# Performance work log

Hardware: AMD Instinct MI355X
Metric: run time of the kernel (lower is better)

Reference implementation:

```python
"""Hybrid YOCO-style decoder trunk (causal).

Layers 0..N_A-1: dilated sliding-window attention (LongNet mixture of dilations) + ConvFFN.
After the last such layer one shared K/V is projected from the residual stream.
Layers N_A..DEPTH-1: differential attention (Diff-Transformer) reading the shared K/V + ConvFFN.
Every sub-layer uses sandwich RMSNorm; one T5 relative-position bias table is shared by all layers.
Input x: (BATCH, SEQ, D_MODEL) float32. Output: (BATCH, SEQ, D_MODEL).
"""
import math
import jax, jax.numpy as jnp
from jax import lax

D_MODEL = 1024
BATCH = 8
SEQ = 4096
DEPTH = 2

N_A_LAYERS = (DEPTH + 1) // 2
N_B_LAYERS = DEPTH - N_A_LAYERS
HEAD_DIM = 64
N_HEADS = D_MODEL // (2 * HEAD_DIM)
DIL_GROUPS = ((128, 1), (512, 4), (2048, 16))
N_GROUPS = len(DIL_GROUPS)
ATTN_BLOCK = 128
DIFF_V_DIM = 2 * HEAD_DIM
D_FF = ((8 * D_MODEL // 3 + 127) // 128) * 128
CONV_WIDTH = 3
NUM_BUCKETS = 32
MAX_DISTANCE = 2048
RMS_EPS = 1e-6
SUBLN_EPS = 1e-5


def rms_norm(x, g, eps=RMS_EPS):
    xf = x.astype(jnp.float32)
    y = xf * lax.rsqrt(jnp.mean(xf * xf, axis=-1, keepdims=True) + eps)
    return (y * g.astype(jnp.float32)).astype(x.dtype)


def rel_bias(table, dist):
    n = jnp.maximum(dist, 0)
    max_exact = NUM_BUCKETS // 2
    nf = jnp.maximum(n, 1).astype(jnp.float32)
    large = max_exact + (jnp.log(nf / max_exact) / math.log(MAX_DISTANCE / max_exact)
                         * (NUM_BUCKETS - max_exact)).astype(jnp.int32)
    large = jnp.minimum(large, NUM_BUCKETS - 1)
    bucket = jnp.where(n < max_exact, n, large)
    return jnp.take(table, bucket, axis=1).astype(jnp.float32)


def dilated_group_attention(q, k, v, table, window, dilation):
    b, s, h, dh = q.shape
    r = dilation
    n = s // r
    wu = window // dilation
    nb = -(-n // ATTN_BLOCK)
    n_p = nb * ATTN_BLOCK

    def to_blocks(t):
        t = t.reshape(b, n, r, h, dh)
        t = jnp.pad(t, ((0, 0), (0, n_p - n), (0, 0), (0, 0), (0, 0)))
        return t.reshape(b, nb, ATTN_BLOCK, r, h, dh)

    def with_prev(t):
        prev = jnp.pad(t, ((0, 0), (1, 0), (0, 0), (0, 0), (0, 0), (0, 0)))[:, :-1]
        return jnp.concatenate([prev, t], axis=2)

    qb = to_blocks(q)
    kc = with_prev(to_blocks(k))
    vc = with_prev(to_blocks(v))

    qi = jnp.arange(ATTN_BLOCK)[:, None]
    ki = jnp.arange(2 * ATTN_BLOCK)[None, :]
    dist_u = qi + ATTN_BLOCK - ki
    band = (dist_u >= 0) & (dist_u <= wu)
    has_prev = (jnp.arange(nb)[:, None, None] > 0) | (ki[None] >= ATTN_BLOCK)
    mask = band[None] & has_prev
    bias = rel_bias(table, dist_u * r)

    logits = jnp.einsum('bnqrhd,bnkrhd->bnrhqk', qb, kc,
                        preferred_element_type=jnp.float32) * (dh ** -0.5) + bias[None, None, None]
    logits = jnp.where(mask[None, :, None, None], logits, -jnp.inf)
    m = jnp.max(logits, axis=-1, keepdims=True)
    p = jnp.exp(logits - m)
    den = jnp.sum(p, axis=-1, keepdims=True)
    o = jnp.einsum('bnrhqk,bnkrhd->bnqrhd', p / den, vc.astype(jnp.float32))
    lse = (m + jnp.log(den))[..., 0]

    o = o.reshape(b, n_p, r, h, dh)[:, :n].reshape(b, s, h, dh)
    lse = lse.transpose(0, 1, 4, 2, 3).reshape(b, n_p, r, h)[:, :n].reshape(b, s, h)
    return o, lse


def dilated_mixer(x, w_in, w_out, table):
    b, s, _ = x.shape
    proj = (x @ w_in).reshape(b, s, N_GROUPS, 3, N_HEADS, HEAD_DIM)
    outs, lses = [], []
    for g, (window, dil) in enumerate(DIL_GROUPS):
        o, lse = dilated_group_attention(proj[:, :, g, 0], proj[:, :, g, 1], proj[:, :, g, 2],
                                         table, window, dil)
        outs.append(o)
        lses.append(lse)
    alpha = jax.nn.softmax(jnp.stack(lses, axis=-1), axis=-1)
    o = jnp.einsum('gbshd,bshg->bshd', jnp.stack(outs), alpha)
    return o.reshape(b, s, N_HEADS * HEAD_DIM).astype(x.dtype) @ w_out


def diff_mixer(x, k_sh, v_sh, w_q, lq1, lk1, lq2, lk2, subln_g, w_out, table, lambda_init):
    b, s, _ = x.shape
    q = (x @ w_q).reshape(b, s, N_HEADS, 2, HEAD_DIM)
    f32 = jnp.float32
    lam = (jnp.exp(jnp.sum(lq1.astype(f32) * lk1.astype(f32)))
           - jnp.exp(jnp.sum(lq2.astype(f32) * lk2.astype(f32))) + lambda_init)
    nq = s // ATTN_BLOCK
    qb = q.reshape(b, nq, ATTN_BLOCK, N_HEADS, 2, HEAD_DIM).transpose(1, 0, 2, 3, 4, 5)
    kpos = jnp.arange(s)
    scale = HEAD_DIM ** -0.5

    def block(args):
        i, qblk = args
        qpos = i * ATTN_BLOCK + jnp.arange(ATTN_BLOCK)
        dist = qpos[:, None] - kpos[None, :]
        bias = rel_bias(table, dist)
        logits = jnp.einsum('bqhcd,bkhcd->bhcqk', qblk, k_sh,
                            preferred_element_type=f32) * scale + bias[None, :, None]
        logits = jnp.where(dist >= 0, logits, -jnp.inf)
        p = jax.nn.softmax(logits, axis=-1)
        a = p[:, :, 0] - lam * p[:, :, 1]
        return jnp.einsum('bhqk,bkhe->bqhe', a, v_sh.astype(f32))

    o = lax.map(block, (jnp.arange(nq), qb))
    o = o.transpose(1, 0, 2, 3, 4).reshape(b, s, N_HEADS, DIFF_V_DIM)
    o = rms_norm(o, subln_g, SUBLN_EPS) * (1.0 - lambda_init)
    return o.reshape(b, s, N_HEADS * DIFF_V_DIM).astype(x.dtype) @ w_out


def conv_ffn(x, w_up, conv_w, conv_b, w_down):
    s = x.shape[1]
    u = x @ w_up
    up = jnp.pad(u, ((0, 0), (CONV_WIDTH - 1, 0), (0, 0)))
    c = conv_b
    for j in range(CONV_WIDTH):
        c = c + conv_w[j] * up[:, j:j + s]
    gate, val = jnp.split(c, 2, axis=-1)
    return (jax.nn.gelu(gate, approximate=False) * val) @ w_down


def setup_inputs(seed: int = 0) -> dict:
    key = jax.random.key(seed)
    ks = jax.random.split(key, 20)
    f32 = jnp.float32
    D = D_MODEL
    qkv_a = N_GROUPS * 3 * N_HEADS * HEAD_DIM
    a_width = N_HEADS * HEAD_DIM
    qk_b = N_HEADS * 2 * HEAD_DIM
    v_b = N_HEADS * DIFF_V_DIM
    nrm = lambda k, shp: jax.random.normal(k, shp, f32)
    return {
        'x': nrm(ks[0], (BATCH, SEQ, D)),
        'rel_bias_table': 0.2 * nrm(ks[1], (N_HEADS, NUM_BUCKETS)),
        'norm_g': 1.0 + 0.05 * nrm(ks[2], (DEPTH, 4, D)),
        'w_in_a': nrm(ks[3], (N_A_LAYERS, D, qkv_a)) * D ** -0.5,
        'w_out_a': nrm(ks[4], (N_A_LAYERS, a_width, D)) * a_width ** -0.5,
        'kv_norm_g': 1.0 + 0.05 * nrm(ks[5], (D,)),
        'w_k_shared': nrm(ks[6], (D, qk_b)) * D ** -0.5,
        'w_v_shared': nrm(ks[7], (D, v_b)) * D ** -0.5,
        'w_q_b': nrm(ks[8], (N_B_LAYERS, D, qk_b)) * D ** -0.5,
        'lam_q1': 0.1 * nrm(ks[9], (N_B_LAYERS, HEAD_DIM)),
        'lam_k1': 0.1 * nrm(ks[10], (N_B_LAYERS, HEAD_DIM)),
        'lam_q2': 0.1 * nrm(ks[11], (N_B_LAYERS, HEAD_DIM)),
        'lam_k2': 0.1 * nrm(ks[12], (N_B_LAYERS, HEAD_DIM)),
        'subln_g': 1.0 + 0.05 * nrm(ks[13], (N_B_LAYERS, DIFF_V_DIM)),
        'w_out_b': nrm(ks[14], (N_B_LAYERS, v_b, D)) * v_b ** -0.5,
        'w_up': nrm(ks[15], (DEPTH, D, 2 * D_FF)) * D ** -0.5,
        'conv_w': nrm(ks[16], (DEPTH, CONV_WIDTH, 2 * D_FF)) * CONV_WIDTH ** -0.5,
        'conv_b': 0.02 * nrm(ks[17], (DEPTH, 2 * D_FF)),
        'w_down': nrm(ks[18], (DEPTH, D_FF, D)) * D_FF ** -0.5,
    }


def reference(x, rel_bias_table, norm_g, w_in_a, w_out_a, kv_norm_g, w_k_shared, w_v_shared,
              w_q_b, lam_q1, lam_k1, lam_q2, lam_k2, subln_g, w_out_b, w_up, conv_w, conv_b,
              w_down):
    b, s, _ = x.shape
    h = x
    k_shared = None
    v_shared = None
    for layer in range(DEPTH):
        g = norm_g[layer]
        if layer < N_A_LAYERS:
            mix = dilated_mixer(rms_norm(h, g[0]), w_in_a[layer], w_out_a[layer], rel_bias_table)
        else:
            j = layer - N_A_LAYERS
            lambda_init = 0.8 - 0.6 * math.exp(-0.3 * layer)
            mix = diff_mixer(rms_norm(h, g[0]), k_shared, v_shared, w_q_b[j],
                             lam_q1[j], lam_k1[j], lam_q2[j], lam_k2[j], subln_g[j],
                             w_out_b[j], rel_bias_table, lambda_init)
        h = h + rms_norm(mix, g[1])
        ff = conv_ffn(rms_norm(h, g[2]), w_up[layer], conv_w[layer], conv_b[layer], w_down[layer])
        h = h + rms_norm(ff, g[3])
        if layer == N_A_LAYERS - 1:
            kv_src = rms_norm(h, kv_norm_g)
            k_shared = (kv_src @ w_k_shared).reshape(b, s, N_HEADS, 2, HEAD_DIM)
            v_shared = (kv_src @ w_v_shared).reshape(b, s, N_HEADS, DIFF_V_DIM)
    return h
```

## Files before the change

### kernel.hip

```cpp
#include <hip/hip_runtime.h>
#include <hip/hip_cooperative_groups.h>
#include <cstdio>
#include <cstdint>
namespace pg8 {
#define PG8_LAS __attribute__((address_space(3)))
typedef unsigned short bf16_t;
typedef short bf16x8 __attribute__((ext_vector_type(8)));
typedef float f32x4 __attribute__((ext_vector_type(4)));
typedef unsigned u32x4 __attribute__((ext_vector_type(4)));
constexpr int BM = 256, BK = 64, HALF = 128, HTB = HALF * BK * 2  , STAGE_BYTES = 8 * HTB, NXCD = 8, WGM = 8;

__host__ __device__ __forceinline__ int lds_byte(int r, int c) { const int st = (r >> 4) * 2 + (c >> 5), rr = r & 15, cc = c & 31, ob = rr * 64 + cc * 2; return st * 1024 + (ob ^ (((ob >> 9) & 1) << 5)); }
__host__ __device__ __forceinline__ void stage_rc(int b, int& R, int& C) { const int st = b / 1024, sb = b % 1024, swz = sb ^ (((sb >> 9) & 1) << 5); R = (st >> 1) * 16 + swz / 64; C = (st & 1) * 32 + (swz % 64) / 2; }
__host__ __device__ __forceinline__ int perm32(int rho) { const int n = rho >> 4, i = rho & 15; return 8 * (i >> 2) + 4 * n + (i & 3); }

struct Unit { int pm, pn; };
struct Gemm { const bf16_t* A; const bf16_t* Bt; int M, N, K; };

struct StaticOrder {
    int nM, nN, nwg, G, c;
    __host__ __device__ void init(int M, int N, int G_, int c_) { nM = M / BM; nN = N / BM; nwg = nM * nN; G = G_; c = c_; }
    __host__ __device__ bool next(int i, Unit& u) const {
        const long L = (long)i * G + c; if (L >= nwg) return false;
        int wgid = (int)L; { const int q = nwg / NXCD, r = nwg % NXCD, xcd = wgid % NXCD, off = wgid / NXCD; wgid = (xcd < r ? xcd * (q + 1) : r * (q + 1) + (xcd - r) * q) + off; }
// ... 176 lines not shown
constexpr float LOG2E = 1.4426950408889634f;
constexpr float C2 = 0.125f * LOG2E;
constexpr float RMS_EPS = 1e-6f, SUBLN_EPS = 1e-5f;
constexpr float LAMBDA_INIT = 0.8f - 0.6f * 0.7408182206817179f;

constexpr size_t MiB = 1u << 20;
constexpr size_t WS_WIN = 1 * MiB, WS_WOA = 10 * MiB, WS_WKVQ = 11 * MiB, WS_WOB = 17 * MiB, WS_WUP0 = 19 * MiB, WS_WUP1 = 30 * MiB;
constexpr size_t WS_WDN0 = 41 * MiB, WS_WDN1 = WS_WDN0 + (size_t)DM * FF * 2;
constexpr size_t WS_TABB = 63 * MiB, WS_TABA = WS_TABB + 256 * 1024;
constexpr size_t WS_PAR = 62 * MiB;
constexpr int PAR_NORMG = 0, PAR_CONVW = 8 * 1024, PAR_CONVB = PAR_CONVW + 6 * 5632, PAR_LAM = PAR_CONVB + 2 * 5632, PAR_SUBG = PAR_LAM + 256, PAR_END = PAR_SUBG + 128;
constexpr size_t WS_XN = 64 * MiB;
constexpr size_t WS_BIG = 128 * MiB;
constexpr size_t WS_GATED = 128 * MiB, WS_PART = 304 * MiB, WS_LAST = 316 * MiB, WS_MIX = 448 * MiB;
constexpr size_t WS_END = 512 * MiB;
constexpr int TABB_STRIDE = 64 + SEQ;

constexpr int LDS_BYTES = 147456;
constexpr int LDS_MISC_OFF = 131072 + 320;
constexpr size_t WS_CTL = 0, CTL_ZERO_BYTES = 65536;

#define GAS __attribute__((address_space(1)))
#define LAS __attribute__((address_space(3)))
typedef unsigned short bf16;
typedef unsigned v4u __attribute__((ext_vector_type(4)));
typedef unsigned v2u __attribute__((ext_vector_type(2)));
typedef float f32x4 __attribute__((ext_vector_type(4)));
#define LDS_WAIT() asm volatile("s_waitcnt lgkmcnt(0)" ::: "memory")
#define LAUNDER_V(x) asm volatile("" : "+v"(x))
#define LAUNDER_S(x) asm volatile("" : "+s"(x))
__device__ __forceinline__ unsigned f2bf(float f) { unsigned u = __builtin_bit_cast(unsigned, f); return (u + 0x7fffu + ((u >> 16) & 1u)) >> 16; }
// ... 56 lines not shown
        if (r < I_SQ) { tr_mat(r, a.in[8], DM, DM, (bf16*)(ws + WS_WKVQ), 2048, norm_g + 4 * DM, 2, scr, lane); continue; } r -= I_SQ;
        if (r < I_SQ) { tr_mat(r, a.in[14], DM, DM, (bf16*)(ws + WS_WOB), 0, nullptr, 0, scr, lane); continue; } r -= I_SQ;
        if (r < I_UP) { tr_mat(r, a.in[15], DM, NUP, (bf16*)(ws + WS_WUP0), 0, norm_g + 2 * DM, 3, scr, lane); continue; } r -= I_UP;
        if (r < I_UP) { tr_mat(r, a.in[15] + (size_t)DM * NUP, DM, NUP, (bf16*)(ws + WS_WUP1), 0, norm_g + 6 * DM, 3, scr, lane); continue; } r -= I_UP;
        if (r < I_DN) { tr_mat(r, a.in[18], FF, DM, (bf16*)(ws + WS_WDN0), 0, nullptr, 0, scr, lane); continue; } r -= I_DN;
        tr_mat(r, a.in[18] + (size_t)FF * DM, FF, DM, (bf16*)(ws + WS_WDN1), 0, nullptr, 0, scr, lane);
    }
    { float* par = (float*)(ws + WS_PAR); const int gt0 = gw * 64 + lane, ngt0 = ngw * 64;
      for (int i = gt0; i < PAR_END; i += ngt0) { float v;
        if (i < PAR_CONVW) v = a.in[2][i]; else if (i < PAR_CONVB) v = a.in[16][i - PAR_CONVW]; else if (i < PAR_LAM) v = a.in[17][i - PAR_CONVB];
        else if (i < PAR_SUBG) { const int k = i - PAR_LAM; v = a.in[9 + (k >> 6)][k & 63]; } else v = a.in[13][i - PAR_SUBG];
        par[i] = v; } }
    const float* table = a.in[1];
    float* tabB = (float*)(ws + WS_TABB); float* tabA = (float*)(ws + WS_TABA);
    const int gt = gw * 64 + lane, ngt = ngw * 64;
    for (int i = gt; i < 8 * TABB_STRIDE; i += ngt) { const int h = i / TABB_STRIDE, d = i % TABB_STRIDE - 64; tabB[i] = d < 0 ? 0.f : table[h * 32 + t5_bucket(d)] * LOG2E; }
    for (int i = gt; i < 3 * 8 * 132; i += ngt) { const int g = i / (8 * 132), h = (i / 132) % 8, du = i % 132; const int r = 1 << (2 * g);
        tabA[i] = du <= 128 ? table[h * 32 + t5_bucket(du * r)] * LOG2E : 0.f; }
    const float* x = a.in[0]; bf16* XN = (bf16*)(ws + WS_XN);
    for (int m = gw; m < TOK; m += ngw) {
        const f32x4* xr = (const f32x4*)(x + (size_t)m * DM) + lane; f32x4 v[4]; float s = 0.f;
#pragma unroll
        for (int j = 0; j < 4; ++j) { v[j] = xr[64 * j]; s += (v[j].x * v[j].x + v[j].y * v[j].y) + (v[j].z * v[j].z + v[j].w * v[j].w); }
        const float rs = 1.f / sqrtf(wave_sum(s) * (1.f / DM) + RMS_EPS);
        v2u* o8 = (v2u*)(XN + (size_t)m * DM) + lane;
#pragma unroll
        for (int j = 0; j < 4; ++j) { v2u w; w.x = pk2(v[j].x * rs, v[j].y * rs); w.y = pk2(v[j].z * rs, v[j].w * rs); o8[64 * j] = w; }
    }
}

__device__ __forceinline__ void rowpass(const bf16* mix, const float* g, const float* hin, float* hout, bf16* xn) {
// ... 14 lines not shown
            v2u* o8 = (v2u*)(xn + (size_t)m * DM) + lane;
#pragma unroll
            for (int j = 0; j < 4; ++j) { v2u w; w.x = pk2(v[j].x * rs2, v[j].y * rs2); w.y = pk2(v[j].z * rs2, v[j].w * rs2); o8[64 * j] = w; }
        }
    }
}

__device__ __forceinline__ void ld8(const bf16* p, float* f) { const v4u w = *(const v4u*)p; f[0] = bflo(w.x); f[1] = bfhi(w.x); f[2] = bflo(w.y); f[3] = bfhi(w.y); f[4] = bflo(w.z); f[5] = bfhi(w.z); f[6] = bflo(w.w); f[7] = bfhi(w.w); }

namespace da {
typedef short bf16x8 __attribute__((ext_vector_type(8)));
typedef short s16x4 __attribute__((ext_vector_type(4)));
typedef short v4i16_t __attribute__((ext_vector_type(4)));
typedef float f32x16 __attribute__((ext_vector_type(16)));
typedef float f32x2_t __attribute__((ext_vector_type(2))); typedef __bf16 bf16x2_t __attribute__((ext_vector_type(2)));
constexpr int KBUF = 0, VBUF = 32768, TABL = 65536, TABL_FLOATS = 128 + SEQ, XCH = 0;
__device__ __forceinline__ unsigned cvtpk(float lo, float hi) { f32x2_t v = {lo, hi}; bf16x2_t b = __builtin_convertvector(v, bf16x2_t); return __builtin_bit_cast(unsigned, b); }
__device__ __forceinline__ s16x4 vtr(const LAS unsigned char* p) { return __builtin_bit_cast(s16x4, __builtin_amdgcn_ds_read_tr16_b64_v4i16((LAS v4i16_t*)p)); }
__device__ __forceinline__ float swapmax(float v) { auto rr = __builtin_amdgcn_permlane32_swap(__float_as_uint(v), __float_as_uint(v), false, false); return fmaxf(__uint_as_float(rr[0]), __uint_as_float(rr[1])); }
__device__ __forceinline__ float swapsum(float v) { auto rr = __builtin_amdgcn_permlane32_swap(__float_as_uint(v), __float_as_uint(v), false, false); return __uint_as_float(rr[0]) + __uint_as_float(rr[1]); }
#define DA_CST0(r) (((r) & 3) + 8 * ((r) >> 2))

__device__ __forceinline__ void diff_unit(int b, int h, int qblk, const bf16* kvq, float lam, const float* subg, bf16* Ob, LAS unsigned char* lds, int wave, int lane) {
    const int r32 = lane & 31, hi = lane >> 5, qt = wave >> 1, c = wave & 1;
    const int q0 = qblk * 128 + qt * 32, NT = 2 * qblk + 2;
    const size_t rowb = (size_t)b * SEQ;
    const LAS float* tabL = (const LAS float*)(lds + TABL);
    bf16x8 qf[4];
    { const bf16* qp = kvq + (rowb + q0 + r32) * NKVQ + 2048 + h * 128 + c * 64 + hi * 8;
#pragma unroll
      for (int d0 = 0; d0 < 4; ++d0) qf[d0] = *(const bf16x8*)(qp + 16 * d0); }
    const bf16* ksrc = kvq + (rowb + lane) * NKVQ + h * 128 + wave * 8;
    const bf16* vsrc = kvq + (rowb + 16 * (wave & 3) + (lane >> 2)) * NKVQ + 1024 + h * 128 + (wave >> 2) * 32 + (lane & 3) * 8;
    const int sdst = wave * 1024 + lane * 16;
    const LAS unsigned char* vb0 = lds + VBUF + ((lane >> 4) & 1) * 32 + (lane & 3) * 8 + (4 * hi + ((lane & 15) >> 2)) * 64;
    f32x16 o[4];
#pragma unroll
    for (int i = 0; i < 4; ++i)
#pragma unroll
        for (int r = 0; r < 16; ++r) o[i][r] = 0.f;
    float m = -INFINITY, l = 0.f;
    v4u kr0, kr1, vr0, vr1;
    kr0 = *(const v4u*)ksrc; kr1 = *(const v4u*)(ksrc + 64); vr0 = *(const v4u*)vsrc; vr1 = *(const v4u*)(vsrc + 64);
    *(LAS v4u*)(lds + KBUF + sdst) = kr0; *(LAS v4u*)(lds + KBUF + 8192 + sdst) = kr1; *(LAS v4u*)(lds + VBUF + sdst) = vr0; *(LAS v4u*)(lds + VBUF + 8192 + sdst) = vr1;
    __syncthreads();
#pragma unroll 1
    for (int kt = 0; kt < NT; ++kt) {
        const int buf = kt & 1; const bool more = kt + 1 < NT;
        if (more) { const size_t off = (size_t)(kt + 1) * 64 * NKVQ; kr0 = *(const v4u*)(ksrc + off); kr1 = *(const v4u*)(ksrc + off + 64); vr0 = *(const v4u*)(vsrc + off); vr1 = *(const v4u*)(vsrc + off + 64); }
        if (64 * kt <= q0 + 31) {
            f32x16 p0, p1;
#pragma unroll
            for (int r = 0; r < 16; ++r) { p0[r] = 0.f; p1[r] = 0.f; }
            const LAS unsigned char* kb = lds + KBUF + buf * 16384 + (8 * c + hi) * 1024 + r32 * 16;
#pragma unroll
            for (int d0 = 0; d0 < 4; ++d0) { const bf16x8 a0 = *(const LAS bf16x8*)(kb + d0 * 2048), a1 = *(const LAS bf16x8*)(kb + d0 * 2048 + 512);
                p0 = __builtin_amdgcn_mfma_f32_32x32x16_bf16(a0, qf[d0], p0, 0, 0, 0); p1 = __builtin_amdgcn_mfma_f32_32x32x16_bf16(a1, qf[d0], p1, 0, 0, 0); }
            const int idx0 = q0 + r32 - 64 * kt - 4 * hi;
            const LAS float* tb = tabL + (128 - 59) + idx0;
#pragma unroll
            for (int r = 0; r < 16; ++r) { p0[r] += tb[59 - DA_CST0(r)]; p1[r] += tb[27 - DA_CST0(r)]; }
            if (64 * kt + 63 > q0) {
#pragma unroll
                for (int r = 0; r < 16; ++r) { if (DA_CST0(r) > idx0) p0[r] = -INFINITY; if (32 + DA_CST0(r) > idx0) p1[r] = -INFINITY; }
            }
            float rm = fmaxf(p0[0], p1[0]);
#pragma unroll
            for (int r = 1; r < 16; ++r) rm = fmaxf(rm, fmaxf(p0[r], p1[r]));
            rm = swapmax(rm);
            const float mn = fmaxf(m, rm); const float al = __builtin_amdgcn_exp2f(m - mn); m = mn;
            float ls = 0.f;
#pragma unroll
            for (int r = 0; r < 16; ++r) { p0[r] = __builtin_amdgcn_exp2f(p0[r] - mn); p1[r] = __builtin_amdgcn_exp2f(p1[r] - mn); ls += p0[r] + p1[r]; }
            l = l * al + ls;
#pragma unroll
            for (int i = 0; i < 4; ++i)
#pragma unroll
                for (int r = 0; r < 16; ++r) o[i][r] *= al;
            v4u pw[4];
#pragma unroll
            for (int x = 0; x < 4; ++x) { pw[0][x] = cvtpk(p0[2 * x], p0[2 * x + 1]); pw[1][x] = cvtpk(p0[8 + 2 * x], p0[9 + 2 * x]); pw[2][x] = cvtpk(p1[2 * x], p1[2 * x + 1]); pw[3][x] = cvtpk(p1[8 + 2 * x], p1[9 + 2 * x]); }
            const LAS unsigned char* vb = vb0 + buf * 16384;
#pragma unroll
            for (int db = 0; db < 4; ++db)
#pragma unroll
                for (int ks = 0; ks < 4; ++ks) { const s16x4 lo = vtr(vb + db * 4096 + ks * 1024), hh = vtr(vb + db * 4096 + ks * 1024 + 512);
                    const bf16x8 vf = (bf16x8){lo[0], lo[1], lo[2], lo[3], hh[0], hh[1], hh[2], hh[3]};
                    o[db] = __builtin_amdgcn_mfma_f32_32x32x16_bf16(vf, __builtin_bit_cast(bf16x8, pw[ks]), o[db], 0, 0, 0); }
        }
        if (more) { const int nb = (buf ^ 1) * 16384; *(LAS v4u*)(lds + KBUF + nb + sdst) = kr0; *(LAS v4u*)(lds + KBUF + nb + 8192 + sdst) = kr1; *(LAS v4u*)(lds + VBUF + nb + sdst) = vr0; *(LAS v4u*)(lds + VBUF + nb + 8192 + sdst) = vr1; }
        __syncthreads();
    }
    const float il = 1.f / swapsum(l);
    LAS float* xch = (LAS float*)(lds + XCH) + (qt * 64) * 64 + lane;
    if (c == 1) {
#pragma unroll
        for (int i = 0; i < 4; ++i)
#pragma unroll
            for (int r = 0; r < 16; ++r) xch[(i * 16 + r) * 64] = o[i][r] * il;
    }
    __syncthreads();
    if (c == 0) {
        float ss = 0.f;
#pragma unroll
        for (int i = 0; i < 4; ++i)
#pragma unroll
            for (int r = 0; r < 16; ++r) { const float v = o[i][r] * il - lam * xch[(i * 16 + r) * 64]; o[i][r] = v; ss += v * v; }
        ss = swapsum(ss);
        const float rs = 1.f / sqrtf(ss * (1.f / 128.f) + SUBLN_EPS) * (1.f - LAMBDA_INIT);
        bf16* op = Ob + (rowb + q0 + r32) * DM + h * 128 + 4 * hi;
#pragma unroll
        for (int i = 0; i < 4; ++i)
#pragma unroll
            for (int rr = 0; rr < 4; ++rr) { const f32x4 sg = *(const f32x4*)(subg + 32 * i + 8 * rr + 4 * hi);
                v2u w; w.x = cvtpk(o[i][4 * rr] * rs * sg.x, o[i][4 * rr + 1] * rs * sg.y); w.y = cvtpk(o[i][4 * rr + 2] * rs * sg.z, o[i][4 * rr + 3] * rs * sg.w);
                *(v2u*)(op + 32 * i + 8 * rr) = w; }
    }
    __syncthreads();
}
}

__device__ __forceinline__ void diff_attn_phase(const bf16* kvq, const float* tabB, const float* par, bf16* Ob, LAS unsigned char* lds) {
    PHASE_IDS
    float lam;
    { const float* lp = par + PAR_LAM; const float p1 = lp[lane] * lp[64 + lane], p2 = lp[128 + lane] * lp[192 + lane]; lam = expf(wave_sum(p1)) - expf(wave_sum(p2)) + LAMBDA_INIT; }
    const float* subg = par + PAR_SUBG;
    const int bh = vcu_ >> 2, j = vcu_ & 3, b = bh >> 3, h = bh & 7;
    { LAS float* tabL = (LAS float*)(lds + da::TABL); const float* src = tabB + h * TABB_STRIDE;
      for (int i = tid_; i < da::TABL_FLOATS; i += NTHR) tabL[i] = i < 64 ? 0.f : src[i - 64]; }
    __syncthreads();
#pragma unroll 1
    for (int u = 0; u < 8; ++u) {
        const int base = 4 * (u >> 1) + j; const int qblk = (u & 1) ? 31 - base : base;
        da::diff_unit(b, h, qblk, kvq, lam, subg, Ob, lds, wave, lane);
    }
}

namespace dl {
using da::bf16x8; using da::s16x4; using da::f32x16; using da::cvtpk; using da::vtr; using da::swapmax; using da::swapsum;
constexpr int STAGE = 0, TAB = 32768;
__device__ __forceinline__ void task(int b, int h, int tb, int g, int ti, const bf16* qkv, bf16* Og, float* LSE, LAS unsigned char* lds, int wave, int lane) {
    const int r32 = lane & 31, hi = lane >> 5;
    const int sh = 2 * g;
    int c, m0;
    if (g == 0) { c = 0; m0 = tb * 512 + 32 * ti; } else if (g == 1) { c = ti & 3; m0 = tb * 128 + 32 * (ti >> 2); } else { c = ti; m0 = tb * 32; }
    const size_t rowb = (size_t)b * SEQ;
    const int gcol = g * 1536 + h * 64;
    const int qtok = ((m0 + r32) << sh) + c;
    bf16x8 qf[4];
// ... 69 lines not shown
#pragma unroll
        for (int rr = 0; rr < 4; ++rr) { v2u w; w.x = cvtpk(o[i][4 * rr] * il, o[i][4 * rr + 1] * il); w.y = cvtpk(o[i][4 * rr + 2] * il, o[i][4 * rr + 3] * il); *(v2u*)(op + 32 * i + 8 * rr) = w; }
    if (hi == 0) LSE[((size_t)g * TOK + rowb + qtok) * 8 + h] = m + __builtin_amdgcn_logf(lt);
}
}

__device__ __forceinline__ void dilated_attn_phase(const bf16* qkv, const float* tabA, bf16* Og, float* LSE, bf16* Oa, LAS unsigned char* lds) {
    PHASE_IDS
#pragma unroll 1
    for (int unit = vcu_; unit < 512; unit += G_) {
        const int b = unit >> 6, h = (unit >> 3) & 7, tb = unit & 7;
        { LAS float* tl = (LAS float*)(lds + dl::TAB); for (int i = tid_; i < 3 * 132; i += NTHR) tl[i] = tabA[((i / 132) * 8 + h) * 132 + (i % 132)]; }
        __syncthreads();
#pragma unroll 1
        for (int i = 0; i < 6; ++i) { const int t = wave + 8 * i; dl::task(b, h, tb, t >> 4, t & 15, qkv, Og, LSE, lds, wave, lane); }
        __threadfence(); __syncthreads(); __threadfence();
        const size_t tok0 = (size_t)b * SEQ + tb * 512;
#pragma unroll 1
        for (int it = tid_; it < 4096; it += NTHR) { const int tk = it >> 3, ch = it & 7; const size_t tok = tok0 + tk;
            const float l0 = LSE[tok * 8 + h], l1 = LSE[((size_t)TOK + tok) * 8 + h], l2 = LSE[((size_t)2 * TOK + tok) * 8 + h];
            const float mx = fmaxf(l0, fmaxf(l1, l2)); float a0 = __builtin_amdgcn_exp2f(l0 - mx), a1 = __builtin_amdgcn_exp2f(l1 - mx), a2 = __builtin_amdgcn_exp2f(l2 - mx);
            const float inv = 1.f / (a0 + a1 + a2); a0 *= inv; a1 *= inv; a2 *= inv;
            float f0[8], f1[8], f2[8]; ld8(Og + tok * AW + h * 64 + ch * 8, f0); ld8(Og + ((size_t)TOK + tok) * AW + h * 64 + ch * 8, f1); ld8(Og + ((size_t)2 * TOK + tok) * AW + h * 64 + ch * 8, f2);
            float r8[8];
#pragma unroll
            for (int e = 0; e < 8; ++e) r8[e] = a0 * f0[e] + a1 * f1[e] + a2 * f2[e];
            v4u w; w.x = pk2(r8[0], r8[1]); w.y = pk2(r8[2], r8[3]); w.z = pk2(r8[4], r8[5]); w.w = pk2(r8[6], r8[7]);
            *(v4u*)(Oa + tok * AW + h * 64 + ch * 8) = w; }
        __syncthreads();
    }
}
// ... 96 lines not shown
    for (;;) {
        sum = 0u; cnt = 0u; mine = 0u;
#pragma unroll
        for (unsigned j = 0; j < 16; ++j) { const unsigned c = xb_ld(&bar[XB_XCNT(j)]); sum += c; cnt += (c > 0u) ? 1u : 0u; mine = (j == x) ? c : mine; }
        if (sum == G) break;
        __builtin_amdgcn_s_sleep(1);
        if ((++sp & 255u) == 0u) { if (xb_ld(&bar[XB_TMO])) break; if (sp > XB_SPIN_CAP) { atomicAdd(&bar[XB_TMO], 1u); break; } }
    }
    nloc = mine > 0u ? mine : 1u; nx = cnt > 0u ? cnt : 1u;
}

__device__ __forceinline__ void xcd_barrier(const XcdBarrier& b) {
    asm volatile("s_waitcnt vmcnt(0)" ::: "memory");
    __syncthreads();
    if (threadIdx.x == 0) {
        unsigned* bar = b.bar;
        __builtin_amdgcn_s_waitcnt(0);
        unsigned nloc = b.st[0], nx = b.st[1];
        if (nloc == 0u) { xcd_barrier_complete(bar, b.x, nloc, nx); b.st[0] = nloc; b.st[1] = nx; }
        const unsigned old = xb_add(&bar[XB_XSUB(b.x)], 1u);
        const unsigned gen = old / nloc;
        if (old + 1u == (gen + 1u) * nloc) {
            __builtin_amdgcn_fence(__ATOMIC_RELEASE, "agent");
            asm volatile("s_waitcnt vmcnt(0)" ::: "memory");
            const unsigned og = xb_add(&bar[XB_TOP], 1u);
            const unsigned tg = og / nx;
            if (og + 1u == (tg + 1u) * nx) xb_add(&bar[XB_TOPGEN], 1u);
            else XB_SPIN(xb_ld(&bar[XB_TOPGEN]) == tg, bar);
            __builtin_amdgcn_fence(__ATOMIC_ACQUIRE, "agent");
            xb_add(&bar[XB_XGEN(b.x)], 1u);
            asm volatile("s_waitcnt vmcnt(0)" ::: "memory");
        } else {
            XB_SPIN(xb_ld(&bar[XB_XGEN(b.x)]) == gen, bar);
            __builtin_amdgcn_fence(__ATOMIC_ACQUIRE, "agent");
            asm volatile("s_waitcnt vmcnt(0)" ::: "memory");
        }
    }
    __syncthreads();
}

namespace cg = cooperative_groups;
#define GEMM_PHASE(A_, B_, M_, N_, K_, O_, LDC_) do { pg8::Gemm g{(const bf16*)(A_), (const bf16*)(B_), M_, N_, K_}; pg8::StaticOrder S; S.init(M_, N_, (int)gridDim.x, (int)blockIdx.x); \
    pg8::EpiBf16<0> E{(bf16*)(O_), LDC_, nullptr, 0, 0, 1.f}; pg8::gemm_phase<pg8::EpiBf16<0>, pg8::StaticOrder, PG8_ALIGN, PG8_SP2>(lds, g, S, E); } while (0)
__global__ void __launch_bounds__(NTHR, 2) fwd(Args a) {
    extern __shared__ __attribute__((aligned(16))) unsigned char lds_raw[];
    LAS unsigned char* lds = (LAS unsigned char*)lds_raw;
    cg::grid_group grid = cg::this_grid();
    { volatile LAS unsigned* misc = (volatile LAS unsigned*)(lds + LDS_MISC_OFF); if (threadIdx.x < 32) misc[threadIdx.x] = 0u; }
    __syncthreads();
    XcdBarrier bar = xcd_barrier_post((unsigned*)(a.ws + WS_CTL) + 1024, (volatile LAS unsigned*)(lds + LDS_MISC_OFF) + 8);
    unsigned char* ws = a.ws;
    prologue(a, lds); grid.sync();
    const float* xin = a.in[0]; float* out = a.out;
#define WSP(T, off) ((T*)(ws + (off)))
#define PARP(off) (WSP(const float, WS_PAR) + (off))
    GEMM_PHASE(WSP(bf16, WS_XN), ws + WS_WIN, TOK, NQKVA, DM, WSP(bf16, WS_BIG), NQKVA); xcd_barrier(bar);
    dilated_attn_phase(WSP(const bf16, WS_BIG), WSP(const float, WS_TABA), WSP(bf16, 416 * MiB), WSP(float, 64 * MiB), WSP(bf16, 68 * MiB), lds); xcd_barrier(bar);
    GEMM_PHASE(WSP(bf16, 68 * MiB), ws + WS_WOA, TOK, DM, AW, WSP(bf16, WS_MIX), DM); xcd_barrier(bar);
    rowpass(WSP(const bf16, WS_MIX), PARP(PAR_NORMG + 1 * DM), xin, out, WSP(bf16, WS_XN)); xcd_barrier(bar);
#pragma unroll 1
    for (int lay = 0; lay < 2; ++lay) {
        if (lay == 1) {
            GEMM_PHASE(WSP(bf16, WS_XN), ws + WS_WKVQ, TOK, NKVQ, DM, WSP(bf16, WS_BIG), NKVQ); xcd_barrier(bar);
            diff_attn_phase(WSP(const bf16, WS_BIG), WSP(const float, WS_TABB), PARP(0), WSP(bf16, 320 * MiB), lds); xcd_barrier(bar);
            GEMM_PHASE(WSP(bf16, 320 * MiB), ws + WS_WOB, TOK, DM, DM, WSP(bf16, WS_MIX), DM); xcd_barrier(bar);
            rowpass(WSP(const bf16, WS_MIX), PARP(PAR_NORMG + 5 * DM), out, out, WSP(bf16, WS_XN)); xcd_barrier(bar);
        }
        { pg8::Gemm g{WSP(const bf16, WS_XN), (const bf16*)(ws + (lay ? WS_WUP1 : WS_WUP0)), TOK, NUP, DM}; pg8::StaticOrder S; S.init(TOK, NUP, (int)gridDim.x, (int)blockIdx.x);
          EpiConvGate E{WSP(bf16, WS_GATED), WSP(float, WS_PART), WSP(float, WS_LAST), PARP(PAR_CONVW + lay * 3 * NUP), PARP(PAR_CONVB + lay * NUP)};
          pg8::gemm_phase<EpiConvGate, pg8::StaticOrder, PG8_ALIGN, PG8_SP2>(lds, g, S, E); }
        xcd_barrier(bar);
        conv_fixup(WSP(const float, WS_PART), WSP(const float, WS_LAST), PARP(PAR_CONVW + lay * 3 * NUP), WSP(bf16, WS_GATED)); xcd_barrier(bar);
        GEMM_PHASE(WSP(bf16, WS_GATED), ws + (lay ? WS_WDN1 : WS_WDN0), TOK, DM, FF, WSP(bf16, WS_MIX), DM); xcd_barrier(bar);
        rowpass(WSP(const bf16, WS_MIX), PARP(PAR_NORMG + (lay * 4 + 3) * DM), out, out, lay == 0 ? WSP(bf16, WS_XN) : (bf16*)nullptr);
        if (lay == 0) xcd_barrier(bar);
    }
}

extern "C" void kernel_launch(void* const* d_in, const int* in_sizes, int n_in, void* d_out, int out_size, void* d_ws, size_t ws_size, hipStream_t stream) {
// ... 20 lines not shown
```

Baseline: 3.875 ms.

## Pipeline diff-attention with async global-to-LDS DMA, triple buffering and software-pipelined softmax

Rewrites the differential attention inner loop. K/V tiles now load straight into LDS with global_load_lds across three rotating slots, and the PV matmul of one tile is interleaved with QK and exp of the next. A lazy rescale (only when the max grows by more than 8) replaces the per-tile o rescale, and the bias table is stored reversed and preloaded into the score accumulator. Work assignment changes so each XCD handles whole batch-head groups, reloading the table per unit. It also drops redundant threadfences in the dilated phase and adds a probe-only MODE template. The cost is more LDS use, extra complexity, and risk from the lazy-rescale numerics and the removed fences.

Measured after the change: 3.208 ms. 17.2% less time.

```diff
diff --git a/kernel.hip b/kernel.hip
--- a/kernel.hip
+++ b/kernel.hip
@@ -214,7 +214,7 @@
 constexpr size_t WS_BIG = 128 * MiB;
 constexpr size_t WS_GATED = 128 * MiB, WS_PART = 304 * MiB, WS_LAST = 316 * MiB, WS_MIX = 448 * MiB;
 constexpr size_t WS_END = 512 * MiB;
-constexpr int TABB_STRIDE = 64 + SEQ;
+constexpr int TABB_STRIDE = SEQ + 128;
 
 constexpr int LDS_BYTES = 147456;
 constexpr int LDS_MISC_OFF = 131072 + 320;
@@ -301,7 +301,7 @@
     const float* table = a.in[1];
     float* tabB = (float*)(ws + WS_TABB); float* tabA = (float*)(ws + WS_TABA);
     const int gt = gw * 64 + lane, ngt = ngw * 64;
-    for (int i = gt; i < 8 * TABB_STRIDE; i += ngt) { const int h = i / TABB_STRIDE, d = i % TABB_STRIDE - 64; tabB[i] = d < 0 ? 0.f : table[h * 32 + t5_bucket(d)] * LOG2E; }
+    for (int i = gt; i < 8 * TABB_STRIDE; i += ngt) { const int h = i / TABB_STRIDE, d = (SEQ + 63) - i % TABB_STRIDE; tabB[i] = d < 0 ? 0.f : table[h * 32 + t5_bucket(d)] * LOG2E; }
     for (int i = gt; i < 3 * 8 * 132; i += ngt) { const int g = i / (8 * 132), h = (i / 132) % 8, du = i % 132; const int r = 1 << (2 * g);
         tabA[i] = du <= 128 ? table[h * 32 + t5_bucket(du * r)] * LOG2E : 0.f; }
     const float* x = a.in[0]; bf16* XN = (bf16*)(ws + WS_XN);
@@ -346,16 +346,60 @@
 typedef short v4i16_t __attribute__((ext_vector_type(4)));
 typedef float f32x16 __attribute__((ext_vector_type(16)));
 typedef float f32x2_t __attribute__((ext_vector_type(2))); typedef __bf16 bf16x2_t __attribute__((ext_vector_type(2)));
-constexpr int KBUF = 0, VBUF = 32768, TABL = 65536, TABL_FLOATS = 128 + SEQ, XCH = 0;
+constexpr int SLOT = 32768, NSLOT = 3, KOFF = 0, VOFF = 16384, TABL = NSLOT * SLOT, TABL_FLOATS = 128 + SEQ, XCH = 0;
 __device__ __forceinline__ unsigned cvtpk(float lo, float hi) { f32x2_t v = {lo, hi}; bf16x2_t b = __builtin_convertvector(v, bf16x2_t); return __builtin_bit_cast(unsigned, b); }
 __device__ __forceinline__ s16x4 vtr(const LAS unsigned char* p) { return __builtin_bit_cast(s16x4, __builtin_amdgcn_ds_read_tr16_b64_v4i16((LAS v4i16_t*)p)); }
+__device__ __forceinline__ void glds16(const void* gsrc, unsigned lds_dst) { unsigned keep;
+    asm volatile("s_mov_b32 %0, m0\n\ts_mov_b32 m0, %2\n\ts_nop 0\n\tglobal_load_lds_dwordx4 %1, off\n\ts_mov_b32 m0, %0" : "=&s"(keep) : "v"(gsrc), "s"(lds_dst) : "memory"); }
 __device__ __forceinline__ float swapmax(float v) { auto rr = __builtin_amdgcn_permlane32_swap(__float_as_uint(v), __float_as_uint(v), false, false); return fmaxf(__uint_as_float(rr[0]), __uint_as_float(rr[1])); }
 __device__ __forceinline__ float swapsum(float v) { auto rr = __builtin_amdgcn_permlane32_swap(__float_as_uint(v), __float_as_uint(v), false, false); return __uint_as_float(rr[0]) + __uint_as_float(rr[1]); }
 #define DA_CST0(r) (((r) & 3) + 8 * ((r) >> 2))
 
-__device__ __forceinline__ void diff_unit(int b, int h, int qblk, const bf16* kvq, float lam, const float* subg, bf16* Ob, LAS unsigned char* lds, int wave, int lane) {
+#define DA_SB() __builtin_amdgcn_sched_barrier(0)
+#define DA_VREAD(dst, db, vbp) do { _Pragma("unroll") for (int ks = 0; ks < 4; ++ks) { dst[2 * ks] = vtr((vbp) + (db) * 4096 + ks * 1024); dst[2 * ks + 1] = vtr((vbp) + (db) * 4096 + ks * 1024 + 512); } } while (0)
+#define DA_VF(src, ks) ((bf16x8){src[2 * (ks)][0], src[2 * (ks)][1], src[2 * (ks)][2], src[2 * (ks)][3], src[2 * (ks) + 1][0], src[2 * (ks) + 1][1], src[2 * (ks) + 1][2], src[2 * (ks) + 1][3]})
+#define DA_EXP2(C, r) do { C[r] = __builtin_amdgcn_exp2f(C[r] - m); C[(r) + 1] = __builtin_amdgcn_exp2f(C[(r) + 1] - m); } while (0)
+#define DA_STEP(DOQK, DOPV, PWP, PWN, T, SO_K, SO_V) do { \
+    f32x16 C0, C1; s16x4 va[8], vc[8]; bf16x8 ka[4]; float fsc = 1.f; bool resc = false; \
+    const LAS unsigned char* vbp = vb0 + (SO_V); const LAS unsigned char* kbp = lds + KOFF + (SO_K) + (8 * c + hi) * 1024 + r32 * 16; \
+    const int idx0 = q0 + r32 - 64 * (T) - 4 * hi; \
+    if (DOQK) { const LAS float* tb = tabL + (SEQ + 63) - idx0; \
+        _Pragma("unroll") for (int r = 0; r < 16; ++r) { C0[r] = tb[DA_CST0(r)]; C1[r] = tb[32 + DA_CST0(r)]; } \
+        _Pragma("unroll") for (int d0 = 0; d0 < 2; ++d0) { ka[2 * d0] = *(const LAS bf16x8*)(kbp + d0 * 2048); ka[2 * d0 + 1] = *(const LAS bf16x8*)(kbp + d0 * 2048 + 512); } } \
+    if (DOPV) DA_VREAD(va, 0, vbp); \
+    DA_SB(); \
+    if (DOQK) { _Pragma("unroll") for (int d0 = 0; d0 < 2; ++d0) { C0 = __builtin_amdgcn_mfma_f32_32x32x16_bf16(ka[2 * d0], qf[d0], C0, 0, 0, 0); C1 = __builtin_amdgcn_mfma_f32_32x32x16_bf16(ka[2 * d0 + 1], qf[d0], C1, 0, 0, 0); } \
+        _Pragma("unroll") for (int d0 = 2; d0 < 4; ++d0) { ka[2 * d0 - 4] = *(const LAS bf16x8*)(kbp + d0 * 2048); ka[2 * d0 - 3] = *(const LAS bf16x8*)(kbp + d0 * 2048 + 512); } \
+        DA_SB(); \
+        _Pragma("unroll") for (int d0 = 2; d0 < 4; ++d0) { C0 = __builtin_amdgcn_mfma_f32_32x32x16_bf16(ka[2 * d0 - 4], qf[d0], C0, 0, 0, 0); C1 = __builtin_amdgcn_mfma_f32_32x32x16_bf16(ka[2 * d0 - 3], qf[d0], C1, 0, 0, 0); } } \
+    if (DOPV) DA_VREAD(vc, 1, vbp); \
+    DA_SB(); \
+    if (DOQK) { \
+        if (64 * (T) + 63 > q0) { _Pragma("unroll") for (int r = 0; r < 16; ++r) { if (DA_CST0(r) > idx0) C0[r] = -INFINITY; if (32 + DA_CST0(r) > idx0) C1[r] = -INFINITY; } } \
+        float rm = fmaxf(C0[0], C1[0]); \
+        _Pragma("unroll") for (int r = 1; r < 16; ++r) rm = fmaxf(rm, fmaxf(C0[r], C1[r])); \
+        rm = swapmax(rm); \
+        resc = __any(rm > m + 8.f);                                     \
+        { const float mn = resc ? fmaxf(m, rm) : m; fsc = __builtin_amdgcn_exp2f(m - mn); m = mn; l *= fsc; } } \
+    DA_SB(); \
+    { float s0 = 0.f, s1 = 0.f; \
+      _Pragma("unroll") for (int g = 0; g < 16; ++g) { \
+        if (DOPV) { if ((g >> 2) & 1) o[g >> 2] = __builtin_amdgcn_mfma_f32_32x32x16_bf16(DA_VF(vc, g & 3), __builtin_bit_cast(bf16x8, PWP[g & 3]), o[g >> 2], 0, 0, 0); \
+                    else o[g >> 2] = __builtin_amdgcn_mfma_f32_32x32x16_bf16(DA_VF(va, g & 3), __builtin_bit_cast(bf16x8, PWP[g & 3]), o[g >> 2], 0, 0, 0); } \
+        if (DOQK) { if (g < 8) { C0[2 * g] = __builtin_amdgcn_exp2f(C0[2 * g] - m); C0[2 * g + 1] = __builtin_amdgcn_exp2f(C0[2 * g + 1] - m); s0 += C0[2 * g]; s1 += C0[2 * g + 1]; asm volatile("" : "+v"(C0), "+v"(s0), "+v"(s1)); } \
+                    else { C1[2 * g - 16] = __builtin_amdgcn_exp2f(C1[2 * g - 16] - m); C1[2 * g - 15] = __builtin_amdgcn_exp2f(C1[2 * g - 15] - m); s0 += C1[2 * g - 16]; s1 += C1[2 * g - 15]; asm volatile("" : "+v"(C1), "+v"(s0), "+v"(s1)); } } \
+        if (DOPV) { if (g == 3) DA_VREAD(va, 2, vbp); if (g == 7) DA_VREAD(vc, 3, vbp); } \
+        DA_SB(); } \
+      if (DOQK) { l += s0 + s1; _Pragma("unroll") for (int x = 0; x < 4; ++x) { PWN[0][x] = cvtpk(C0[2 * x], C0[2 * x + 1]); PWN[1][x] = cvtpk(C0[8 + 2 * x], C0[9 + 2 * x]); PWN[2][x] = cvtpk(C1[2 * x], C1[2 * x + 1]); PWN[3][x] = cvtpk(C1[8 + 2 * x], C1[9 + 2 * x]); } } \
+      else { _Pragma("unroll") for (int x = 0; x < 4; ++x) PWN[x] = (v4u){0u, 0u, 0u, 0u}; } } \
+    if (DOQK && resc) { _Pragma("unroll") for (int i = 0; i < 4; ++i) _Pragma("unroll") for (int r = 0; r < 16; ++r) o[i][r] *= fsc; } \
+  } while (0)
+
+template <int MODE> __device__ __forceinline__ void diff_unit(int b, int h, int qblk, const bf16* kvq, float lam, const float* subg, bf16* Ob, LAS unsigned char* lds, int wave, int lane) {
+    LAUNDER_V(lane);
     const int r32 = lane & 31, hi = lane >> 5, qt = wave >> 1, c = wave & 1;
     const int q0 = qblk * 128 + qt * 32, NT = 2 * qblk + 2;
+    const int NTw = (q0 + 31) / 64 + 1;
     const size_t rowb = (size_t)b * SEQ;
     const LAS float* tabL = (const LAS float*)(lds + TABL);
     bf16x8 qf[4];
@@ -364,67 +408,38 @@
       for (int d0 = 0; d0 < 4; ++d0) qf[d0] = *(const bf16x8*)(qp + 16 * d0); }
     const bf16* ksrc = kvq + (rowb + lane) * NKVQ + h * 128 + wave * 8;
     const bf16* vsrc = kvq + (rowb + 16 * (wave & 3) + (lane >> 2)) * NKVQ + 1024 + h * 128 + (wave >> 2) * 32 + (lane & 3) * 8;
-    const int sdst = wave * 1024 + lane * 16;
-    const LAS unsigned char* vb0 = lds + VBUF + ((lane >> 4) & 1) * 32 + (lane & 3) * 8 + (4 * hi + ((lane & 15) >> 2)) * 64;
+    const unsigned dma_lds = (unsigned)(uintptr_t)(lds + wave * 1024);
+    const LAS unsigned char* vb0 = lds + VOFF + ((lane >> 4) & 1) * 32 + (lane & 3) * 8 + (4 * hi + ((lane & 15) >> 2)) * 64;
     f32x16 o[4];
 #pragma unroll
     for (int i = 0; i < 4; ++i)
 #pragma unroll
         for (int r = 0; r < 16; ++r) o[i][r] = 0.f;
     float m = -INFINITY, l = 0.f;
-    v4u kr0, kr1, vr0, vr1;
-    kr0 = *(const v4u*)ksrc; kr1 = *(const v4u*)(ksrc + 64); vr0 = *(const v4u*)vsrc; vr1 = *(const v4u*)(vsrc + 64);
-    *(LAS v4u*)(lds + KBUF + sdst) = kr0; *(LAS v4u*)(lds + KBUF + 8192 + sdst) = kr1; *(LAS v4u*)(lds + VBUF + sdst) = vr0; *(LAS v4u*)(lds + VBUF + 8192 + sdst) = vr1;
+    v4u pw[4];
+#pragma unroll
+    for (int k = 0; k < 4; ++k) pw[k] = (v4u){0u, 0u, 0u, 0u};
+#define DA_DMA(t, so) do { const size_t off_ = (size_t)(t) * 64 * NKVQ; const unsigned d_ = (unsigned)__builtin_amdgcn_readfirstlane((int)(dma_lds + (so))); \
+        glds16(ksrc + off_, d_ + KOFF); glds16(ksrc + off_ + 64, d_ + KOFF + 8192); glds16(vsrc + off_, d_ + VOFF); glds16(vsrc + off_ + 64, d_ + VOFF + 8192); } while (0)
+    asm volatile("" : "+v"(qf[0]), "+v"(qf[1]), "+v"(qf[2]), "+v"(qf[3]));
+    DA_DMA(0, 0);
+    int so_m1 = 2 * SLOT, so_0 = 0, so_p1 = SLOT;
+#define DA_ITER(PWP, PWN) do { \
+        asm volatile("s_waitcnt vmcnt(0)" ::: "memory"); __builtin_amdgcn_s_barrier(); asm volatile("" ::: "memory"); DA_SB(); \
+        if (MODE != 2) { if (t + 1 < NT) DA_DMA(t + 1, so_p1); } \
+        if (MODE != 1) { if (t < NTw) DA_STEP(true, true, PWP, PWN, t, so_0, so_m1);       \
+        else if (t == NTw) DA_STEP(false, true, PWP, PWN, t, so_0, so_m1); } \
+        { const int tmp_ = so_m1; so_m1 = so_0; so_0 = so_p1; so_p1 = tmp_; } ++t; } while (0)
+    int t = 0;
+#pragma unroll 1
+    for (int it = 0; it < NT + 1; ++it) DA_ITER(pw, pw);
+#undef DA_ITER
+#undef DA_DMA
     __syncthreads();
-#pragma unroll 1
-    for (int kt = 0; kt < NT; ++kt) {
-        const int buf = kt & 1; const bool more = kt + 1 < NT;
-        if (more) { const size_t off = (size_t)(kt + 1) * 64 * NKVQ; kr0 = *(const v4u*)(ksrc + off); kr1 = *(const v4u*)(ksrc + off + 64); vr0 = *(const v4u*)(vsrc + off); vr1 = *(const v4u*)(vsrc + off + 64); }
-        if (64 * kt <= q0 + 31) {
-            f32x16 p0, p1;
-#pragma unroll
-            for (int r = 0; r < 16; ++r) { p0[r] = 0.f; p1[r] = 0.f; }
-            const LAS unsigned char* kb = lds + KBUF + buf * 16384 + (8 * c + hi) * 1024 + r32 * 16;
-#pragma unroll
-            for (int d0 = 0; d0 < 4; ++d0) { const bf16x8 a0 = *(const LAS bf16x8*)(kb + d0 * 2048), a1 = *(const LAS bf16x8*)(kb + d0 * 2048 + 512);
-                p0 = __builtin_amdgcn_mfma_f32_32x32x16_bf16(a0, qf[d0], p0, 0, 0, 0); p1 = __builtin_amdgcn_mfma_f32_32x32x16_bf16(a1, qf[d0], p1, 0, 0, 0); }
-            const int idx0 = q0 + r32 - 64 * kt - 4 * hi;
-            const LAS float* tb = tabL + (128 - 59) + idx0;
-#pragma unroll
-            for (int r = 0; r < 16; ++r) { p0[r] += tb[59 - DA_CST0(r)]; p1[r] += tb[27 - DA_CST0(r)]; }
-            if (64 * kt + 63 > q0) {
-#pragma unroll
-                for (int r = 0; r < 16; ++r) { if (DA_CST0(r) > idx0) p0[r] = -INFINITY; if (32 + DA_CST0(r) > idx0) p1[r] = -INFINITY; }
-            }
-            float rm = fmaxf(p0[0], p1[0]);
-#pragma unroll
-            for (int r = 1; r < 16; ++r) rm = fmaxf(rm, fmaxf(p0[r], p1[r]));
-            rm = swapmax(rm);
-            const float mn = fmaxf(m, rm); const float al = __builtin_amdgcn_exp2f(m - mn); m = mn;
-            float ls = 0.f;
-#pragma unroll
-            for (int r = 0; r < 16; ++r) { p0[r] = __builtin_amdgcn_exp2f(p0[r] - mn); p1[r] = __builtin_amdgcn_exp2f(p1[r] - mn); ls += p0[r] + p1[r]; }
-            l = l * al + ls;
-#pragma unroll
-            for (int i = 0; i < 4; ++i)
-#pragma unroll
-                for (int r = 0; r < 16; ++r) o[i][r] *= al;
-            v4u pw[4];
-#pragma unroll
-            for (int x = 0; x < 4; ++x) { pw[0][x] = cvtpk(p0[2 * x], p0[2 * x + 1]); pw[1][x] = cvtpk(p0[8 + 2 * x], p0[9 + 2 * x]); pw[2][x] = cvtpk(p1[2 * x], p1[2 * x + 1]); pw[3][x] = cvtpk(p1[8 + 2 * x], p1[9 + 2 * x]); }
-            const LAS unsigned char* vb = vb0 + buf * 16384;
-#pragma unroll
-            for (int db = 0; db < 4; ++db)
-#pragma unroll
-                for (int ks = 0; ks < 4; ++ks) { const s16x4 lo = vtr(vb + db * 4096 + ks * 1024), hh = vtr(vb + db * 4096 + ks * 1024 + 512);
-                    const bf16x8 vf = (bf16x8){lo[0], lo[1], lo[2], lo[3], hh[0], hh[1], hh[2], hh[3]};
-                    o[db] = __builtin_amdgcn_mfma_f32_32x32x16_bf16(vf, __builtin_bit_cast(bf16x8, pw[ks]), o[db], 0, 0, 0); }
-        }
-        if (more) { const int nb = (buf ^ 1) * 16384; *(LAS v4u*)(lds + KBUF + nb + sdst) = kr0; *(LAS v4u*)(lds + KBUF + nb + 8192 + sdst) = kr1; *(LAS v4u*)(lds + VBUF + nb + sdst) = vr0; *(LAS v4u*)(lds + VBUF + nb + 8192 + sdst) = vr1; }
-        __syncthreads();
-    }
+    int lane_e = lane; LAUNDER_V(lane_e);
+    const int r32e = lane_e & 31, hie = lane_e >> 5;
     const float il = 1.f / swapsum(l);
-    LAS float* xch = (LAS float*)(lds + XCH) + (qt * 64) * 64 + lane;
+    LAS float* xch = (LAS float*)(lds + XCH) + (qt * 64) * 64 + lane_e;
     if (c == 1) {
 #pragma unroll
         for (int i = 0; i < 4; ++i)
@@ -440,11 +455,11 @@
             for (int r = 0; r < 16; ++r) { const float v = o[i][r] * il - lam * xch[(i * 16 + r) * 64]; o[i][r] = v; ss += v * v; }
         ss = swapsum(ss);
         const float rs = 1.f / sqrtf(ss * (1.f / 128.f) + SUBLN_EPS) * (1.f - LAMBDA_INIT);
-        bf16* op = Ob + (rowb + q0 + r32) * DM + h * 128 + 4 * hi;
+        bf16* op = Ob + ((size_t)b * SEQ + qblk * 128 + qt * 32 + r32e) * DM + h * 128 + 4 * hie;
 #pragma unroll
         for (int i = 0; i < 4; ++i)
 #pragma unroll
-            for (int rr = 0; rr < 4; ++rr) { const f32x4 sg = *(const f32x4*)(subg + 32 * i + 8 * rr + 4 * hi);
+            for (int rr = 0; rr < 4; ++rr) { const f32x4 sg = *(const f32x4*)(subg + 32 * i + 8 * rr + 4 * hie);
                 v2u w; w.x = cvtpk(o[i][4 * rr] * rs * sg.x, o[i][4 * rr + 1] * rs * sg.y); w.y = cvtpk(o[i][4 * rr + 2] * rs * sg.z, o[i][4 * rr + 3] * rs * sg.w);
                 *(v2u*)(op + 32 * i + 8 * rr) = w; }
     }
@@ -452,19 +467,21 @@
 }
 }
 
-__device__ __forceinline__ void diff_attn_phase(const bf16* kvq, const float* tabB, const float* par, bf16* Ob, LAS unsigned char* lds) {
+template <int MODE> __device__ __forceinline__ void diff_attn_phase(const bf16* kvq, const float* tabB, const float* par, bf16* Ob, LAS unsigned char* lds) {
     PHASE_IDS
     float lam;
     { const float* lp = par + PAR_LAM; const float p1 = lp[lane] * lp[64 + lane], p2 = lp[128 + lane] * lp[192 + lane]; lam = expf(wave_sum(p1)) - expf(wave_sum(p2)) + LAMBDA_INIT; }
     const float* subg = par + PAR_SUBG;
-    const int bh = vcu_ >> 2, j = vcu_ & 3, b = bh >> 3, h = bh & 7;
-    { LAS float* tabL = (LAS float*)(lds + da::TABL); const float* src = tabB + h * TABB_STRIDE;
-      for (int i = tid_; i < da::TABL_FLOATS; i += NTHR) tabL[i] = i < 64 ? 0.f : src[i - 64]; }
-    __syncthreads();
+    const int xcd_ = vcu_ >> 5, wi = vcu_ & 31;
+    LAS float* tabL = (LAS float*)(lds + da::TABL);
+    for (int i = tid_; i < 16384 / 4; i += NTHR) ((LAS unsigned*)(lds + (da::NSLOT - 1) * da::SLOT + da::VOFF))[i] = 0u;
 #pragma unroll 1
     for (int u = 0; u < 8; ++u) {
-        const int base = 4 * (u >> 1) + j; const int qblk = (u & 1) ? 31 - base : base;
-        da::diff_unit(b, h, qblk, kvq, lam, subg, Ob, lds, wave, lane);
+        const int bh = xcd_ * 8 + u, b = bh >> 3, h = bh & 7;
+        const int base = (wi + 8 * (u >> 1)) & 31; const int qblk = (u & 1) ? 31 - base : base;
+        { const float* src = tabB + h * TABB_STRIDE; for (int i = tid_; i < da::TABL_FLOATS; i += NTHR) tabL[i] = src[i]; }
+        __syncthreads();
+        da::diff_unit<MODE>(b, h, qblk, kvq, lam, subg, Ob, lds, wave, lane);
     }
 }
 
@@ -564,7 +581,7 @@
         __syncthreads();
 #pragma unroll 1
         for (int i = 0; i < 6; ++i) { const int t = wave + 8 * i; dl::task(b, h, tb, t >> 4, t & 15, qkv, Og, LSE, lds, wave, lane); }
-        __threadfence(); __syncthreads(); __threadfence();
+        __syncthreads();
         const size_t tok0 = (size_t)b * SEQ + tb * 512;
 #pragma unroll 1
         for (int it = tid_; it < 4096; it += NTHR) { const int tk = it >> 3, ch = it & 7; const size_t tok = tok0 + tk;
@@ -691,11 +708,12 @@
     asm volatile("s_waitcnt vmcnt(0)" ::: "memory");
     __syncthreads();
     if (threadIdx.x == 0) {
-        unsigned* bar = b.bar;
+        unsigned* bar = b.bar; asm volatile("" : "+s"(bar));
         __builtin_amdgcn_s_waitcnt(0);
+        unsigned bx_ = b.x; asm volatile("" : "+s"(bx_));
         unsigned nloc = b.st[0], nx = b.st[1];
-        if (nloc == 0u) { xcd_barrier_complete(bar, b.x, nloc, nx); b.st[0] = nloc; b.st[1] = nx; }
-        const unsigned old = xb_add(&bar[XB_XSUB(b.x)], 1u);
+        if (nloc == 0u) { xcd_barrier_complete(bar, bx_, nloc, nx); b.st[0] = nloc; b.st[1] = nx; }
+        const unsigned old = xb_add(&bar[XB_XSUB(bx_)], 1u);
         const unsigned gen = old / nloc;
         if (old + 1u == (gen + 1u) * nloc) {
             __builtin_amdgcn_fence(__ATOMIC_RELEASE, "agent");
@@ -705,10 +723,10 @@
             if (og + 1u == (tg + 1u) * nx) xb_add(&bar[XB_TOPGEN], 1u);
             else XB_SPIN(xb_ld(&bar[XB_TOPGEN]) == tg, bar);
             __builtin_amdgcn_fence(__ATOMIC_ACQUIRE, "agent");
-            xb_add(&bar[XB_XGEN(b.x)], 1u);
+            xb_add(&bar[XB_XGEN(bx_)], 1u);
             asm volatile("s_waitcnt vmcnt(0)" ::: "memory");
         } else {
-            XB_SPIN(xb_ld(&bar[XB_XGEN(b.x)]) == gen, bar);
+            XB_SPIN(xb_ld(&bar[XB_XGEN(bx_)]) == gen, bar);
             __builtin_amdgcn_fence(__ATOMIC_ACQUIRE, "agent");
             asm volatile("s_waitcnt vmcnt(0)" ::: "memory");
         }
@@ -739,7 +757,10 @@
     for (int lay = 0; lay < 2; ++lay) {
         if (lay == 1) {
             GEMM_PHASE(WSP(bf16, WS_XN), ws + WS_WKVQ, TOK, NKVQ, DM, WSP(bf16, WS_BIG), NKVQ); xcd_barrier(bar);
-            diff_attn_phase(WSP(const bf16, WS_BIG), WSP(const float, WS_TABB), PARP(0), WSP(bf16, 320 * MiB), lds); xcd_barrier(bar);
+            diff_attn_phase<0>(WSP(const bf16, WS_BIG), WSP(const float, WS_TABB), PARP(0), WSP(bf16, 320 * MiB), lds); xcd_barrier(bar);
+#ifdef PROBE_MODE
+            diff_attn_phase<PROBE_MODE>(WSP(const bf16, WS_BIG), WSP(const float, WS_TABB), PARP(0), WSP(bf16, 384 * MiB), lds); xcd_barrier(bar);
+#endif
             GEMM_PHASE(WSP(bf16, 320 * MiB), ws + WS_WOB, TOK, DM, DM, WSP(bf16, WS_MIX), DM); xcd_barrier(bar);
             rowpass(WSP(const bf16, WS_MIX), PARP(PAR_NORMG + 5 * DM), out, out, WSP(bf16, WS_XN)); xcd_barrier(bar);
         }
```
